# Kernel tuning notes

Measured on AMD Instinct MI355X. Metric: run time of the kernel, lower is better.

The kernel has to match this reference:

```python
"""Hybrid decoder block: parallel gated token mixers (sliding-window GQA with attention sinks + forgetting attention), squared-ReLU MLP channel mixer, pre-RMSNorm, final RMSNorm.

Inputs:
  x          (BATCH, SEQ, D_MODEL) float32 residual stream
  positions  (BATCH, SEQ) int32 token positions (rotary angles of the sliding-window mixer)
  per-layer parameters stacked on a leading DEPTH axis, final_norm (D_MODEL,)
Output:
  (BATCH, SEQ, D_MODEL) float32
"""
import jax, jax.numpy as jnp
from jax import lax
import numpy as np

D_MODEL = 2048
BATCH = 4
SEQ = 8192
DEPTH = 1

HEAD_DIM = 64
SWA_Q_HEADS = 16
SWA_KV_HEADS = 2
SWA_GROUP = SWA_Q_HEADS // SWA_KV_HEADS
WINDOW = 128
FOX_HEADS = 16
FOX_BLOCK = 128
D_FF = 4 * D_MODEL
ROPE_THETA = 10000.0
RMS_EPS = 1e-6

SWA_Q_W = SWA_Q_HEADS * HEAD_DIM
SWA_KV_W = SWA_KV_HEADS * HEAD_DIM
FOX_W = FOX_HEADS * HEAD_DIM
IN_WIDTHS = (SWA_Q_W, SWA_KV_W, SWA_KV_W, FOX_W, FOX_W, FOX_W, FOX_HEADS, D_MODEL, D_MODEL)
D_IN = sum(IN_WIDTHS)
IN_SPLITS = tuple(int(v) for v in np.cumsum(IN_WIDTHS)[:-1])


def rmsnorm(x, gain):
    xf = x.astype(jnp.float32)
    out = xf * lax.rsqrt(jnp.mean(xf * xf, axis=-1, keepdims=True) + RMS_EPS) * gain.astype(jnp.float32)
    return out.astype(x.dtype)


def apply_rope(t, positions):
    inv_freq = ROPE_THETA ** (-jnp.arange(0, HEAD_DIM, 2, dtype=jnp.float32) / HEAD_DIM)
    ang = positions.astype(jnp.float32)[..., None] * inv_freq
    cos = jnp.cos(ang)[:, :, None, :]
    sin = jnp.sin(ang)[:, :, None, :]
    tf = t.astype(jnp.float32)
    t1, t2 = tf[..., : HEAD_DIM // 2], tf[..., HEAD_DIM // 2:]
    out = jnp.concatenate([t1 * cos - t2 * sin, t2 * cos + t1 * sin], axis=-1)
    return out.astype(t.dtype)


def sliding_window_gqa_sinks(q, k, v, sinks):
    """Causal sliding-window GQA with per-head attention sinks, in banded blocks.
    q: (B, S, Hq, D); k, v: (B, S, Hkv, D); sinks: (Hq,). Returns (B, S, Hq*D)."""
    B, S = q.shape[0], q.shape[1]
    nb = S // WINDOW
    scale = HEAD_DIM ** -0.5
    qb = q.reshape(B, nb, WINDOW, SWA_KV_HEADS, SWA_GROUP, HEAD_DIM)
    kb = k.reshape(B, nb, WINDOW, SWA_KV_HEADS, HEAD_DIM)
    vb = v.reshape(B, nb, WINDOW, SWA_KV_HEADS, HEAD_DIM)
    pad = ((0, 0), (1, 0), (0, 0), (0, 0), (0, 0))
    kk = jnp.concatenate([jnp.pad(kb, pad)[:, :-1], kb], axis=2)
    vv = jnp.concatenate([jnp.pad(vb, pad)[:, :-1], vb], axis=2)
    logits = jnp.einsum('bnqhgd,bnkhd->bnhgqk', qb, kk).astype(jnp.float32) * scale
    blk = jnp.arange(nb)[:, None, None]
    qi = jnp.arange(WINDOW)[None, :, None] + WINDOW
    kj = jnp.arange(2 * WINDOW)[None, None, :]
    diff = qi - kj
    allowed = (diff >= 0) & (diff < WINDOW) & (blk * WINDOW + kj - WINDOW >= 0)
    logits = jnp.where(allowed[None, :, None, None], logits, -jnp.inf)
    sink_col = jnp.broadcast_to(
        sinks.astype(jnp.float32).reshape(SWA_KV_HEADS, SWA_GROUP)[None, None, :, :, None, None],
        logits.shape[:-1] + (1,))
    probs = jax.nn.softmax(jnp.concatenate([logits, sink_col], axis=-1), axis=-1)[..., :-1]
    out = jnp.einsum('bnhgqk,bnkhd->bnqhgd', probs.astype(v.dtype), vv)
    return out.reshape(B, S, SWA_Q_HEADS * HEAD_DIM)


def forgetting_attention(q, k, v, log_f):
    """Causal softmax attention with cumulative forget-gate bias (FoX), swept in query blocks.
    q, k, v: (B, S, H, D); log_f: (B, S, H) float32. Returns (B, S, H*D)."""
    B, S = q.shape[0], q.shape[1]
    nb = S // FOX_BLOCK
    scale = HEAD_DIM ** -0.5
    qh = jnp.transpose(q, (0, 2, 1, 3))
    kh = jnp.transpose(k, (0, 2, 1, 3))
    vh = jnp.transpose(v, (0, 2, 1, 3))
    c = jnp.cumsum(jnp.transpose(log_f, (0, 2, 1)), axis=-1)
    key_pos = jnp.arange(S)

    def block(i):
        start = i * FOX_BLOCK
        qi = lax.dynamic_slice_in_dim(qh, start, FOX_BLOCK, axis=2)
        ci = lax.dynamic_slice_in_dim(c, start, FOX_BLOCK, axis=2)
        logits = jnp.einsum('bhqd,bhkd->bhqk', qi, kh).astype(jnp.float32) * scale
        logits = logits + (ci[..., :, None] - c[..., None, :])
        qpos = start + jnp.arange(FOX_BLOCK)
        causal = key_pos[None, :] <= qpos[:, None]
        logits = jnp.where(causal[None, None], logits, -jnp.inf)
        probs = jax.nn.softmax(logits, axis=-1)
        return jnp.einsum('bhqk,bhkd->bhqd', probs.astype(vh.dtype), vh)

    out = lax.map(block, jnp.arange(nb))
    out = jnp.transpose(out, (1, 0, 3, 2, 4))
    return out.reshape(B, S, FOX_HEADS * HEAD_DIM)


def setup_inputs(seed: int = 0) -> dict:
    key = jax.random.key(seed)
    ks = jax.random.split(key, 14)
    f32 = jnp.float32
    x = jax.random.normal(ks[0], (BATCH, SEQ, D_MODEL), f32)
    positions = jnp.broadcast_to(jnp.arange(SEQ, dtype=jnp.int32)[None, :], (BATCH, SEQ))
    attn_norm = 1.0 + 0.05 * jax.random.normal(ks[1], (DEPTH, D_MODEL), f32)
    w_in = jax.random.normal(ks[2], (DEPTH, D_MODEL, D_IN), f32) * D_MODEL ** -0.5
    fox_f_bias = jax.random.uniform(ks[3], (DEPTH, FOX_HEADS), f32, 1.0, 6.0)
    swa_sinks = 0.5 * jax.random.normal(ks[4], (DEPTH, SWA_Q_HEADS), f32)
    w_branch_swa = jax.random.normal(ks[5], (DEPTH, SWA_Q_W, D_MODEL), f32) * SWA_Q_W ** -0.5
    w_branch_fox = jax.random.normal(ks[6], (DEPTH, FOX_W, D_MODEL), f32) * FOX_W ** -0.5
    w_out = jax.random.normal(ks[7], (DEPTH, D_MODEL, D_MODEL), f32) * D_MODEL ** -0.5
    mlp_norm = 1.0 + 0.05 * jax.random.normal(ks[8], (DEPTH, D_MODEL), f32)
    w_up = jax.random.normal(ks[9], (DEPTH, D_MODEL, D_FF), f32) * D_MODEL ** -0.5
    w_down = jax.random.normal(ks[10], (DEPTH, D_FF, D_MODEL), f32) * D_FF ** -0.5
    final_norm = 1.0 + 0.05 * jax.random.normal(ks[11], (D_MODEL,), f32)
    return {"x": x, "positions": positions, "attn_norm": attn_norm, "w_in": w_in,
            "fox_f_bias": fox_f_bias, "swa_sinks": swa_sinks, "w_branch_swa": w_branch_swa,
            "w_branch_fox": w_branch_fox, "w_out": w_out, "mlp_norm": mlp_norm,
            "w_up": w_up, "w_down": w_down, "final_norm": final_norm}


def reference(x, positions, attn_norm, w_in, fox_f_bias, swa_sinks, w_branch_swa,
              w_branch_fox, w_out, mlp_norm, w_up, w_down, final_norm):
    B, S = x.shape[0], x.shape[1]
    for l in range(DEPTH):
        h = rmsnorm(x, attn_norm[l])
        proj = jnp.einsum('bsd,de->bse', h, w_in[l])
        (a_q, a_k, a_v, f_q, f_k, f_v, f_logit, g_a, g_b) = jnp.split(proj, IN_SPLITS, axis=-1)
        a_q = apply_rope(a_q.reshape(B, S, SWA_Q_HEADS, HEAD_DIM), positions)
        a_k = apply_rope(a_k.reshape(B, S, SWA_KV_HEADS, HEAD_DIM), positions)
        a_v = a_v.reshape(B, S, SWA_KV_HEADS, HEAD_DIM)
        o_a = sliding_window_gqa_sinks(a_q, a_k, a_v, swa_sinks[l])
        log_f = jax.nn.log_sigmoid(f_logit.astype(jnp.float32) + fox_f_bias[l].astype(jnp.float32))
        o_b = forgetting_attention(f_q.reshape(B, S, FOX_HEADS, HEAD_DIM),
                                   f_k.reshape(B, S, FOX_HEADS, HEAD_DIM),
                                   f_v.reshape(B, S, FOX_HEADS, HEAD_DIM), log_f)
        merged = (jax.nn.sigmoid(g_a) * jnp.einsum('bse,ed->bsd', o_a, w_branch_swa[l])
                  + jax.nn.sigmoid(g_b) * jnp.einsum('bse,ed->bsd', o_b, w_branch_fox[l]))
        x = x + jnp.einsum('bsd,de->bse', merged, w_out[l])
        h = rmsnorm(x, mlp_norm[l])
        u = jax.nn.relu(jnp.einsum('bsd,df->bsf', h, w_up[l]))
        x = x + jnp.einsum('bsf,fd->bsd', u * u, w_down[l])
    return rmsnorm(x, final_norm)
```

## Files before the change

kernel.hip:

```cpp
#include <hip/hip_runtime.h>
#include <hip/hip_cooperative_groups.h>
#include <cstdio>
#include <cstdint>
namespace cg = cooperative_groups;

constexpr int BATCH = 4, SEQ = 8192, DM = 2048, M = BATCH * SEQ, DFF = 8192, NIN = 8704  , DIN = 8464;
constexpr float RMS_EPS = 1e-6f;
constexpr float LOG2E = 1.4426950408889634f;
constexpr float C2 = 0.125f * 1.4426950408889634f;

constexpr size_t MiB = 1u << 20;
constexpr size_t WS_CTL = 0, CTL_ZERO_BYTES = 1 * MiB;
constexpr size_t WS_WIN = 1 * MiB, WS_WBS = 35 * MiB, WS_WBF = 39 * MiB, WS_WOUT = 43 * MiB, WS_WUP = 51 * MiB, WS_WDN = 83 * MiB;
constexpr size_t WS_CS = 115 * MiB;
constexpr size_t WS_FL = 123 * MiB, WS_C = 125 * MiB;
constexpr size_t WS_FK = 128 * MiB, WS_FV = 192 * MiB, WS_X1B = 128 * MiB;
constexpr size_t WS_XN = 256 * MiB, WS_MG = 256 * MiB;
constexpr size_t WS_AQ = 384 * MiB, WS_FQ = 448 * MiB, WS_G = 512 * MiB;
constexpr size_t WS_U = 256 * MiB;
constexpr size_t WS_AK = 768 * MiB, WS_AV = 776 * MiB, WS_END = 784 * MiB;

namespace pg8 {
#define PG8_LAS __attribute__((address_space(3)))
typedef unsigned short bf16_t;
typedef short bf16x8 __attribute__((ext_vector_type(8)));
typedef float f32x4 __attribute__((ext_vector_type(4)));
typedef unsigned u32x4 __attribute__((ext_vector_type(4)));
typedef unsigned u32x2 __attribute__((ext_vector_type(2)));
constexpr int BM = 256, BK = 64, HALF = 128, HTB = HALF * BK * 2  , STAGE_BYTES = 8 * HTB, NXCD = 8, WGM = 8;

__host__ __device__ __forceinline__ int lds_byte(int r, int c) { const int st = (r >> 4) * 2 + (c >> 5), rr = r & 15, cc = c & 31, ob = rr * 64 + cc * 2; return st * 1024 + (ob ^ (((ob >> 9) & 1) << 5)); }
__host__ __device__ __forceinline__ void stage_rc(int b, int& R, int& C) { const int st = b / 1024, sb = b % 1024, swz = sb ^ (((sb >> 9) & 1) << 5); R = (st >> 1) * 16 + swz / 64; C = (st & 1) * 32 + (swz % 64) / 2; }
__host__ __device__ __forceinline__ int perm32(int rho) { const int n = rho >> 4, i = rho & 15; return 8 * (i >> 2) + 4 * n + (i & 3); }

struct Unit { int pm, pn, z; };
struct Gemm { const bf16_t* A0; const bf16_t* B0; const bf16_t* A1; const bf16_t* B1; int K; };

struct StaticOrder {
    int nM, nN, nwg, G, c;
    __host__ __device__ void init(int M_, int N_, int G_, int c_) { nM = M_ / BM; nN = N_ / BM; nwg = nM * nN; G = G_; c = c_; }
    __host__ __device__ bool next(int i, Unit& u) const {
        const long L = (long)i * G + c; if (L >= nwg) return false;
        int wgid = (int)L; { const int q = nwg / NXCD, r = nwg % NXCD, xcd = wgid % NXCD, off = wgid / NXCD; wgid = (xcd < r ? xcd * (q + 1) : r * (q + 1) + (xcd - r) * q) + off; }
        const int nig = WGM * nN, gid = wgid / nig, fm = gid * WGM, gsz = (nM - fm) < WGM ? (nM - fm) : WGM;
        u.pm = fm + ((wgid % nig) % gsz); u.pn = (wgid % nig) / gsz; u.z = 0; return true;
    }
};
struct PairOrder {
    StaticOrder s;
    __host__ __device__ bool next(int i, Unit& u) const { const bool ok = s.next(i >> 1, u); u.z = i & 1; return ok; }
};

__device__ __forceinline__ unsigned cvt_pk_bf16(float lo, float hi) { unsigned r; asm("v_cvt_pk_bf16_f32 %0, %1, %2" : "=v"(r) : "v"(lo), "v"(hi)); return r; }
__device__ __forceinline__ float bf_lo(unsigned w) { return __uint_as_float(w << 16); }
__device__ __forceinline__ float bf_hi(unsigned w) { return __uint_as_float(w & 0xffff0000u); }
__device__ __forceinline__ float sigmoidf_(float x) { return __builtin_amdgcn_rcpf(1.0f + __builtin_amdgcn_exp2f(-x * LOG2E)); }


struct EpiIn {
    static constexpr bool PERM = true;
    unsigned char* ws;
    __device__ __forceinline__ bool keep(const Unit&) const { return false; }
    __device__ __forceinline__ void operator()(f32x4 (&acc)[2][2][4][2], const Unit& u, int wr, int wc, int fr, int fq) const {
        const int pn = u.pn; const int row0 = u.pm * BM + wr * 64 + fr;
        if (pn <= 16) {
            size_t doff; int pitch, colbase; bool rope = false; float sc = 1.f;
            if (pn < 4) { doff = WS_AQ; pitch = 1024; colbase = (4 * pn + wc) * 64; rope = true; sc = C2; }
            else if (pn == 4) { if (wc < 2) { doff = WS_AK; pitch = 128; colbase = wc * 64; rope = true; } else { doff = WS_AV; pitch = 128; colbase = (wc - 2) * 64; } }
            else { const int t = pn - 5, seg = t >> 2, tin = t & 3; doff = WS_FQ; if (seg == 1) doff = WS_FK; if (seg == 2) doff = WS_FV; pitch = 1024; colbase = (4 * tin + wc) * 64; sc = seg == 0 ? C2 : 1.f; }
            bf16_t* dst = (bf16_t*)(ws + doff); const float* cs = (const float*)(ws + WS_CS);
#pragma unroll
            for (int ai = 0; ai < 2; ++ai)
#pragma unroll
// ... 316 lines not shown
  return max2f(__uint_as_float(rr[0]),__uint_as_float(rr[1]));
}
__device__ __forceinline__ void pv(f32x16*o,int vb,bf16x8 pa0,bf16x8 pa1,bf16x8 pa2,bf16x8 pa3){
  #pragma unroll
  for(int d0=0;d0<2;++d0){s16x4 lo[4],hi[4];
    #pragma unroll
    for(int ks=0;ks<4;++ks){
      asm volatile("ds_read_b64_tr_b16 %0,%1 offset:%c2":"=&v"(lo[ks]):"v"(vb),"i"(d0*4096+ks*1024):"memory");
      asm volatile("ds_read_b64_tr_b16 %0,%1 offset:%c2":"=&v"(hi[ks]):"v"(vb),"i"(d0*4096+ks*1024+512):"memory");}
    asm volatile("s_waitcnt lgkmcnt(0)":::"memory");SBAR();
    #define PK(k) (bf16x8){lo[k][0],lo[k][1],lo[k][2],lo[k][3],hi[k][0],hi[k][1],hi[k][2],hi[k][3]}
    o[d0]=__builtin_amdgcn_mfma_f32_32x32x16_bf16(pa0,PK(0),o[d0],0,0,0);
    o[d0]=__builtin_amdgcn_mfma_f32_32x32x16_bf16(pa1,PK(1),o[d0],0,0,0);
    o[d0]=__builtin_amdgcn_mfma_f32_32x32x16_bf16(pa2,PK(2),o[d0],0,0,0);
    o[d0]=__builtin_amdgcn_mfma_f32_32x32x16_bf16(pa3,PK(3),o[d0],0,0,0);
    #undef PK
  }
}

typedef __attribute__((address_space(3))) const f32x4v* lds_f4ptr;
__device__ __forceinline__ void fill_bias(f32x16&c0,f32x16&c1,lds_cptr cb,float negmh){
  #pragma unroll
  for(int g=0;g<4;++g){ const f32x4v v=*(lds_f4ptr)(cb+g*32), w=*(lds_f4ptr)(cb+128+g*32);
    #pragma unroll
    for(int i=0;i<4;++i){ c0[4*g+i]=negmh-v[i]; c1[4*g+i]=negmh-w[i]; } }
}
#ifndef ATTN_STORE16
#define ATTN_STORE16(p,v) (*(u32x4*)(p)=(v))
#endif
template<int THRL,bool FOX,int KP> __device__ __forceinline__ void attn_unit(int b,int h,int qb,const bf16*Q,const bf16*__restrict__ K,const bf16*__restrict__ V,bf16*O,const float*__restrict__ Cb,float sink2,char*shm){
  int tid_=threadIdx.x; asm volatile("":"+v"(tid_));
  const int tid=tid_,lane=tid&63,r32=lane&31,hi=lane>>5; const int wid=__builtin_amdgcn_readfirstlane(tid>>6);
  const long rowbase=(long)b*SEQ; const int q0=qb*QB;
  const bf16*Qw=Q+(rowbase+q0+wid*QBLK)*DM+h*D;
  const int kvh=FOX?h:(h>>3); const int T0=FOX?0:(qb==0?0:4*qb-2);
  const bf16*Kh=K+(rowbase+(long)T0*KVBLK)*KP+kvh*D,*Vh=V+(rowbase+(long)T0*KVBLK)*KP+kvh*D; const float*Cs=FOX?Cb+lane:nullptr;
  const unsigned lds0=(unsigned)(uintptr_t)shm;
  float*wsf=(float*)(shm+LDS_WS)+wid*64;
  const bf16*ksrc=Kh+(long)lane*KP+wid*8;
  const bf16*vsrc=Vh+(long)(16*(wid&3)+(lane>>2))*KP+(wid>>2)*32+(lane&3)*8;
  const unsigned kdst=lds0+LDS_K+wid*1024, vdst=lds0+LDS_V+wid*1024;
  #define DMA_K(t,slot) glds16(ksrc+(long)(t)*KVBLK*KP,(unsigned)__builtin_amdgcn_readfirstlane(kdst+(slot)))
  #define DMA_C(t) do{ if(FOX) glds4(Cs+(long)(t)*KVBLK,(unsigned)__builtin_amdgcn_readfirstlane(lds0+LDS_CB+(((t)&3)<<8))); }while(0)
  #define PREFILL(X0,X1,t) do{ if(FOX){ fill_bias(X0,X1,cb0+(((t)&3)<<8),-mhat); } else { _Pragma("unroll") for(int r=0;r<16;++r){X0[r]=-mhat;X1[r]=-mhat;} } }while(0)
  #define DMA_V(t,slot) glds16(vsrc+(long)(t)*KVBLK*KP,(unsigned)__builtin_amdgcn_readfirstlane(vdst+(slot)))
  const int vb0=(int)(lds0+LDS_V)+((lane>>4)&1)*32+(lane&3)*8+(4*hi+((lane&15)>>2))*64;
  const char*Kbase=shm+LDS_K; bf16x8 kf[8];
  const lds_cptr shm3=(lds_cptr)shm; const lds_cptr cb0=shm3+LDS_CB+hi*16; const lds_cptr kp0=shm3+LDS_K+hi*1024+r32*16; const lds_cptr vp0=shm3+LDS_V+((lane>>4)&1)*32+(lane&3)*8+(4*hi+((lane&15)>>2))*64;
  const int NT=FOX?(q0+QB)/KVBLK:(qb==0?4:6);
  DMA_K(0,0);DMA_C(0);DMA_V(0,0);DMA_K(1,SLOTB);DMA_C(1);
  bf16x8 qr[4];
  #pragma unroll
  for(int d0=0;d0<4;++d0)qr[d0]=*reinterpret_cast<const bf16x8*>(&Qw[(long)r32*DM+d0*16+hi*8]);
  float mhat=0.f,l_reg=0.f;f32x16 o[2];o[0]=f32x16{};o[1]=f32x16{};
  const int qrel=wid*QBLK+r32;
  #define CMASK(P0,P1,t) do{int jb_=(t)-(NT-4); if(!FOX||jb_>=0)cmask<!FOX>(P0,P1,jb_,qrel,hi);}while(0)
  bool resc=false;
  #define START(P0,P1) do{ float rm=rowmax(P0,P1); if(!FOX) rm=(rm==-INFINITY)?0.f:rm; resc=false; \
    { const float dl=rm; mhat=fadd_s(mhat,dl); \
      _Pragma("unroll") for(int r=0;r<16;++r){P0[r]=fsub_s(P0[r],dl);P1[r]=fsub_s(P1[r],dl);} } \
    _Pragma("unroll") for(int r=0;r<16;++r)P0[r]=__builtin_amdgcn_exp2f(P0[r]); }while(0)
  #define RESC() do{ if(resc){ asm volatile("s_waitcnt lgkmcnt(0)":::"memory"); \
      _Pragma("unroll") for(int d_=0;d_<2;++d_) _Pragma("unroll") for(int r=0;r<16;++r)o[d_][r]*=wsf[crow(r,hi)]; } }while(0)
  f32x16 pA0,pA1,pB0,pB1;
  int sl_prev=0,sl_cur=0,sl_next=SLOTB;
  #define ROT() do{sl_prev=sl_cur;sl_cur=sl_next;sl_next=(sl_next==(NSLOT-1)*SLOTB)?0:sl_next+SLOTB;}while(0)
  DMA_K(2,2*SLOTB);DMA_C(2);
  if(FOX){WAIT_BAR(5);}else{WAIT_BAR(3);}
  PREFILL(pA0,pA1,0); qkt(pA0,pA1,Kbase,qr,r32,hi);asm volatile("s_nop 15\n\ts_nop 7":"+v"(pA0),"+v"(pA1));CMASK(pA0,pA1,0);
  START(pA0,pA1);
  _Pragma("unroll") for(int r=0;r<16;++r)pA1[r]=__builtin_amdgcn_exp2f(pA1[r]);
  WAIT_BAR(0);
  DMA_K(3,0);DMA_C(3);DMA_V(1,SLOTB);
  ROT();
  kload8(kf,kp0+sl_cur);
  if(FOX){ WAIT_BAR(3); }else{ WAIT_BAR(2); }
  s16x4 vlo[NVB],vhi[NVB]; u32x4 pw0,pw1,pw2,pw3;
  #define PKW(P,B) cvtpk_s(P[B],P[B+1])
  #define PAF(k) __builtin_bit_cast(bf16x8,pw##k)
  #define VFR(j) (bf16x8){vlo[(j)%NVB][0],vlo[(j)%NVB][1],vlo[(j)%NVB][2],vlo[(j)%NVB][3],vhi[(j)%NVB][0],vhi[(j)%NVB][1],vhi[(j)%NVB][2],vhi[(j)%NVB][3]}
  #define PIN(x) asm volatile("":"+v"(x))
  #define MX3(a,b,c) __builtin_fmaxf(__builtin_fmaxf((a),(b)),(c))
  #define GAPA(MF,A0,A1,A2,A3,W0,W1,PW) do{ MF; sacc+=A0; sacc+=A1; sacc+=A2; sacc+=A3; PIN(sacc); W0; W1; PIN(PW); SBAR(); }while(0)
  #define EX(v) __builtin_amdgcn_exp2f(v)
  #define GAPB(MF,VR,X,B) do{ MF; VR; X[B]=EX(X[B]); X[B+1]=EX(X[B+1]); X[B+2]=EX(X[B+2]); X[B+3]=EX(X[B+3]); PIN(X); SBAR(); }while(0)
  #define VOFF(j) ((((j)&1)*4096)+(((j)>>1)*1024))
  #define VRD(j) do{ if((j)>=0&&(j)<8){ vlo[(j)%NVB]=vtr(vp_+VOFF(j)); vhi[(j)%NVB]=vtr(vp_+VOFF(j)+512); } }while(0)
  #define KRD(G,j) do{ if(G){ kload2(kf,kp0+sl_next,j); SBAR(); } }while(0)
  #define STEP(C0,C1,P0,P1,t,GK,GV,GL) do{ SBAR(); PREFILL(C0,C1,t); SBAR(); \
    const lds_cptr vp_=vp0+sl_prev; \
    VRD(0-(8-NVB)); SBAR(); float sacc=(P0[0]+P0[1]); \
    GAPA(C0=__builtin_amdgcn_mfma_f32_32x32x16_bf16(kf[0],qr[0],C0,0,0,0), P0[2],P0[3],P0[4],P0[5],     pw0[0]=PKW(P0,0), pw0[1]=PKW(P0,2), pw0); \
    VRD(1-(8-NVB)); SBAR(); GAPA(C1=__builtin_amdgcn_mfma_f32_32x32x16_bf16(kf[1],qr[0],C1,0,0,0), P0[6],P0[7],P0[8],P0[9],     pw0[2]=PKW(P0,4), pw0[3]=PKW(P0,6), pw0); \
    VRD(2-(8-NVB)); SBAR(); GAPA(C0=__builtin_amdgcn_mfma_f32_32x32x16_bf16(kf[2],qr[1],C0,0,0,0),   P0[10],P0[11],P0[12],P0[13], pw1[0]=PKW(P0,8), pw1[1]=PKW(P0,10), pw1); \
    VRD(3-(8-NVB)); SBAR(); GAPA(C1=__builtin_amdgcn_mfma_f32_32x32x16_bf16(kf[3],qr[1],C1,0,0,0),   P0[14],P0[15],P1[0],P1[1],   pw1[2]=PKW(P0,12),pw1[3]=PKW(P0,14), pw1); \
    VRD(4-(8-NVB)); SBAR(); GAPA(C0=__builtin_amdgcn_mfma_f32_32x32x16_bf16(kf[4],qr[2],C0,0,0,0),   P1[2],P1[3],P1[4],P1[5],     pw2[0]=PKW(P1,0), pw2[1]=PKW(P1,2), pw2); \
    VRD(5-(8-NVB)); SBAR(); GAPA(C1=__builtin_amdgcn_mfma_f32_32x32x16_bf16(kf[5],qr[2],C1,0,0,0),   P1[6],P1[7],P1[8],P1[9],     pw2[2]=PKW(P1,4), pw2[3]=PKW(P1,6), pw2); \
    VRD(6-(8-NVB)); SBAR(); GAPA(C0=__builtin_amdgcn_mfma_f32_32x32x16_bf16(kf[6],qr[3],C0,0,0,0),   P1[10],P1[11],P1[12],P1[13], pw3[0]=PKW(P1,8), pw3[1]=PKW(P1,10), pw3); \
    VRD(7-(8-NVB)); SBAR(); GAPA(C1=__builtin_amdgcn_mfma_f32_32x32x16_bf16(kf[7],qr[3],C1,0,0,0),   P1[14],P1[15],0.f,0.f,       pw3[2]=PKW(P1,12),pw3[3]=PKW(P1,14), pw3); \
    l_reg+=sacc; \
    if(GK){DMA_K((t)+3,sl_cur);DMA_C((t)+3);} if(GV){DMA_V((t)+1,sl_next);} \
    CMASK(C0,C1,t); \
    { float a=MX3(C0[0],C0[1],C1[0]),b=MX3(C0[2],C0[3],C1[1]); a=MX3(a,C1[2],C1[3]); \
      _Pragma("unroll") for(int r=4;r<16;r+=4){a=MX3(a,C0[r],C0[r+1]);b=MX3(b,C0[r+2],C0[r+3]);a=MX3(a,C1[r],C1[r+1]);b=MX3(b,C1[r+2],C1[r+3]);} \
      float rm=__builtin_fmaxf(a,b); { auto rr=__builtin_amdgcn_permlane32_swap(__float_as_uint(rm),__float_as_uint(rm),false,false); rm=__builtin_fmaxf(__uint_as_float(rr[0]),__uint_as_float(rr[1])); } \
      resc=false; \
      if(__builtin_expect(__any(rm>(float)THRL),0)){ const float dl=__builtin_fmaxf(rm,0.f); mhat+=dl; \
        _Pragma("unroll") for(int r=0;r<16;++r){C0[r]-=dl;C1[r]-=dl;} \
        const float f=__builtin_amdgcn_exp2f(-dl); l_reg*=f; if(hi==0)wsf[r32]=f; resc=true; } } \
    SBAR(); \
    GAPB(o[0]=__builtin_amdgcn_mfma_f32_32x32x16_bf16(PAF(0),VFR(0),o[0],0,0,0), VRD(0+NVB), C0,0); \
    GAPB(o[1]=__builtin_amdgcn_mfma_f32_32x32x16_bf16(PAF(0),VFR(1),o[1],0,0,0), VRD(1+NVB), C0,4); \
    KRD(GL,0); GAPB(o[0]=__builtin_amdgcn_mfma_f32_32x32x16_bf16(PAF(1),VFR(2),o[0],0,0,0), VRD(2+NVB), C0,8); \
    KRD(GL,1); GAPB(o[1]=__builtin_amdgcn_mfma_f32_32x32x16_bf16(PAF(1),VFR(3),o[1],0,0,0), VRD(3+NVB), C0,12); \
    KRD(GL,2); GAPB(o[0]=__builtin_amdgcn_mfma_f32_32x32x16_bf16(PAF(2),VFR(4),o[0],0,0,0), VRD(4+NVB), C1,0); \
    KRD(GL,3); GAPB(o[1]=__builtin_amdgcn_mfma_f32_32x32x16_bf16(PAF(2),VFR(5),o[1],0,0,0), VRD(5+NVB), C1,4); \
    GAPB(o[0]=__builtin_amdgcn_mfma_f32_32x32x16_bf16(PAF(3),VFR(6),o[0],0,0,0), VRD(6+NVB), C1,8); \
    GAPB(o[1]=__builtin_amdgcn_mfma_f32_32x32x16_bf16(PAF(3),VFR(7),o[1],0,0,0), VRD(7+NVB), C1,12); \
    }while(0)
  int t=1;
  #undef CMASK
  #define CMASK(P0,P1,t) do{}while(0)
  for(;t+5<NT;t+=2){
    STEP(pB0,pB1,pA0,pA1,t,true,true,true);     if(FOX){WAIT_BAR(3);}else{WAIT_BAR(2);} RESC(); ROT();
    STEP(pA0,pA1,pB0,pB1,t+1,true,true,true);   if(FOX){WAIT_BAR(3);}else{WAIT_BAR(2);} RESC(); ROT();
  }
  #undef CMASK
  #define CMASK(P0,P1,t) do{int jb_=(t)-(NT-4); if(!FOX||jb_>=0)cmask<!FOX>(P0,P1,jb_,qrel,hi);}while(0)
  #define ENDW(tt) do{ if((tt)+3<NT){ if(FOX){WAIT_BAR(3);}else{WAIT_BAR(2);} } else if((tt)+2<NT){WAIT_BAR(1);} else {WAIT_BAR(0);} }while(0)
  for(;t+1<NT;t+=2){
    STEP(pB0,pB1,pA0,pA1,t,(t+3<NT),(t+1<NT),(t+1<NT));       ENDW(t);   RESC(); ROT();
    STEP(pA0,pA1,pB0,pB1,t+1,(t+4<NT),(t+2<NT),(t+2<NT));     ENDW(t+1); RESC(); ROT();
  }
  STEP(pB0,pB1,pA0,pA1,NT-1,false,false,false); RESC();
  { float sacc=pB0[0]+pB0[1]; _Pragma("unroll") for(int r=2;r<16;++r)sacc+=pB0[r]; _Pragma("unroll") for(int r=0;r<16;++r)sacc+=pB1[r]; l_reg+=sacc;
    pw0=(u32x4){PKW(pB0,0),PKW(pB0,2),PKW(pB0,4),PKW(pB0,6)};pw1=(u32x4){PKW(pB0,8),PKW(pB0,10),PKW(pB0,12),PKW(pB0,14)};pw2=(u32x4){PKW(pB1,0),PKW(pB1,2),PKW(pB1,4),PKW(pB1,6)};pw3=(u32x4){PKW(pB1,8),PKW(pB1,10),PKW(pB1,12),PKW(pB1,14)};
    SBAR(); pv(o,vb0+sl_cur,PAF(0),PAF(1),PAF(2),PAF(3)); }
  #undef PKW
  #undef PAF
  #undef VFR
  #undef PIN
  #undef MX3
  #undef GAPA
  #undef GAPB
  #undef EX
  #undef VRD
  #undef VOFF
  #undef KRD
  #undef STEP
  #undef ENDW
  {auto rr=__builtin_amdgcn_permlane32_swap(__float_as_uint(l_reg),__float_as_uint(l_reg),false,false);l_reg=__uint_as_float(rr[0])+__uint_as_float(rr[1]);}
  if(!FOX) l_reg+=__builtin_amdgcn_exp2f(sink2-mhat);
  if(hi==0)wsf[32+r32]=l_reg;asm volatile("s_waitcnt lgkmcnt(0)":::"memory");
  float rli[16];
  #pragma unroll
  for(int r=0;r<16;++r)rli[r]=__builtin_amdgcn_rcpf(wsf[32+crow(r,hi)]);
  bf16*Ow=O+(rowbase+q0+wid*QBLK)*DM+h*D;
  { bf16*stg=(bf16*)(shm+LDS_OST)+wid*2048;
    #pragma unroll
    for(int r=0;r<16;++r){const int orow=crow(r,hi);
      #pragma unroll
      for(int d0=0;d0<2;++d0)stg[orow*64+d0*32+r32]=(bf16)(cvtpk_s(o[d0][r]*rli[r],0.f)&0xffffu);}
    asm volatile("s_waitcnt lgkmcnt(0)":::"memory");
    #pragma unroll
    for(int i=0;i<4;++i){const int row=i*8+(lane>>3),ch=lane&7; const u32x4 v=*(const u32x4*)(stg+row*64+ch*8); ATTN_STORE16(Ow+(long)row*DM+ch*8,v);} }
  asm volatile("s_waitcnt lgkmcnt(0)\n\ts_barrier":::"memory");
  #undef DMA_K
  #undef DMA_V
  #undef DMA_C
  #undef PREFILL
  #undef CMASK
  #undef START
  #undef RESC
  #undef ROT
}
constexpr int ATTN_LDS_BYTES=LDS_BYTES;
#undef SBAR
#undef WAIT_BAR
}

#ifndef NAIVE_SWA
#define NAIVE_SWA 0
#endif
#ifndef NAIVE_FOX
#define NAIVE_FOX 0
#endif
#define LAS __attribute__((address_space(3)))
typedef unsigned short bf16;
typedef float f32x4 __attribute__((ext_vector_type(4)));
typedef unsigned v4u __attribute__((ext_vector_type(4)));
typedef unsigned v2u __attribute__((ext_vector_type(2)));
constexpr int NWAVES = 8;
constexpr int RING_BYTES = 131072, LDS_BYTES = 147456;

__device__ __forceinline__ float wave_sum(float v) {
#pragma unroll
    for (int o = 1; o < 64; o <<= 1) v += __shfl_xor(v, o);
    return v;
}
#define LDS_WAIT() asm volatile("s_waitcnt lgkmcnt(0)" ::: "memory")

__device__ __forceinline__ void tr_item(const float* W, int K, int N, bf16* WT, int dst_row0, int src_col0, int nvalid, int kb, const float* kscale, LAS float* scr, int lane) {
    const int k0 = 64 * kb, c = lane & 31;
#pragma unroll 8
    for (int i = 0; i < 32; ++i) { const int kk = 2 * i + (lane >> 5); float v = 0.f; if (c < nvalid) v = W[(size_t)(k0 + kk) * N + src_col0 + c]; if (kscale) v *= kscale[k0 + kk]; scr[kk * 33 + c] = v; }
    LDS_WAIT(); asm volatile("" ::: "memory");
    const int ch = lane & 7;
#pragma unroll
    for (int j = 0; j < 4; ++j) { const int n = (lane >> 3) + 8 * j; const LAS float* s = scr + (8 * ch) * 33 + n;
        v4u o; o.x = pg8::cvt_pk_bf16(s[0 * 33], s[1 * 33]); o.y = pg8::cvt_pk_bf16(s[2 * 33], s[3 * 33]); o.z = pg8::cvt_pk_bf16(s[4 * 33], s[5 * 33]); o.w = pg8::cvt_pk_bf16(s[6 * 33], s[7 * 33]);
        *(v4u*)(WT + (size_t)(dst_row0 + n) * K + k0 + 8 * ch) = o; }
    LDS_WAIT(); asm volatile("" ::: "memory");
}
__device__ __forceinline__ void win_map(int db, int& src, int& nv) {
    const int pn = db >> 3, bj = (db >> 2) & 1, wc = db & 3; nv = 32;
    if (pn < 4) src = (4 * pn + wc) * 64 + 32 * bj;
    else if (pn == 4) src = (wc < 2 ? 1024 + wc * 64 : 1152 + (wc - 2) * 64) + 32 * bj;
    else if (pn < 17) { const int t = pn - 5; src = 1280 + (t >> 2) * 1024 + (4 * (t & 3) + wc) * 64 + 32 * bj; }
    else if (pn < 33) src = 4368 + (db - 136) * 32;
    else { src = 4352; nv = (db == 264) ? 16 : 0; }
}

struct Args { const float* x; const int* pos; const float* attn_norm; const float* w_in; const float* fbias; const float* sinks; const float* w_bs; const float* w_bf;
              const float* w_out; const float* mlp_norm; const float* w_up; const float* w_dn; const float* final_norm; float* out; unsigned char* ws; };

__device__ __forceinline__ void rms_row_to_bf16(const float* xrow, const float* gain, bf16* orow, int lane) {
    const f32x4* xr = (const f32x4*)xrow + lane; f32x4 v[8]; float s = 0.f;
#pragma unroll
    for (int j = 0; j < 8; ++j) { v[j] = xr[64 * j]; s += (v[j].x * v[j].x + v[j].y * v[j].y) + (v[j].z * v[j].z + v[j].w * v[j].w); }
    const float rstd = __builtin_amdgcn_rsqf(wave_sum(s) * (1.f / DM) + RMS_EPS);
    const f32x4* gr = (const f32x4*)gain + lane; v2u* o8 = (v2u*)orow + lane;
#pragma unroll
    for (int j = 0; j < 8; ++j) { const f32x4 g = gr[64 * j]; v2u w; w.x = pg8::cvt_pk_bf16(v[j].x * rstd * g.x, v[j].y * rstd * g.y); w.y = pg8::cvt_pk_bf16(v[j].z * rstd * g.z, v[j].w * rstd * g.w); o8[64 * j] = w; }
}

__device__ __forceinline__ void p0_prologue(const Args& a, LAS unsigned char* lds, int vcu, int G, int wave, int lane) {
    unsigned char* ws = a.ws;
    LAS float* scr = (LAS float*)(lds + wave * 16384);
    const int gw = vcu * NWAVES + wave, NGW = G * NWAVES;
    constexpr int I_IN = (NIN / 32) * (DM / 64), I_BS = (DM / 32) * (1024 / 64), I_OUT = (DM / 32) * (DM / 64), I_UP = (DFF / 32) * (DM / 64), I_DN = (DM / 32) * (DFF / 64);
    constexpr int NITEMS = I_IN + 2 * I_BS + I_OUT + I_UP + I_DN;
    for (int it = gw; it < NITEMS; it += NGW) {
        int r = it;
        if (r < I_IN) { const int db = r / (DM / 64), kb = r % (DM / 64); int src, nv; win_map(db, src, nv); tr_item(a.w_in, DM, DIN, (bf16*)(ws + WS_WIN), db * 32, src, nv, kb, nullptr, scr, lane); continue; } r -= I_IN;
        if (r < I_BS) { const int db = r / 16, kb = r % 16; tr_item(a.w_bs, 1024, DM, (bf16*)(ws + WS_WBS), db * 32, db * 32, 32, kb, nullptr, scr, lane); continue; } r -= I_BS;
        if (r < I_BS) { const int db = r / 16, kb = r % 16; tr_item(a.w_bf, 1024, DM, (bf16*)(ws + WS_WBF), db * 32, db * 32, 32, kb, nullptr, scr, lane); continue; } r -= I_BS;
        if (r < I_OUT) { const int db = r / 32, kb = r % 32; tr_item(a.w_out, DM, DM, (bf16*)(ws + WS_WOUT), db * 32, db * 32, 32, kb, nullptr, scr, lane); continue; } r -= I_OUT;
        if (r < I_UP) { const int db = r / 32, kb = r % 32; tr_item(a.w_up, DM, DFF, (bf16*)(ws + WS_WUP), db * 32, db * 32, 32, kb, a.mlp_norm, scr, lane); continue; } r -= I_UP;
        { const int db = r / 128, kb = r % 128; tr_item(a.w_dn, DFF, DM, (bf16*)(ws + WS_WDN), db * 32, db * 32, 32, kb, nullptr, scr, lane); }
    }
    for (int m = gw; m < M; m += NGW) rms_row_to_bf16(a.x + (size_t)m * DM, a.attn_norm, (bf16*)(ws + WS_XN) + (size_t)m * DM, lane);
    float* cs = (float*)(ws + WS_CS);
    for (int e = gw * 64 + lane; e < M * 32; e += NGW * 64) {
        const int tok = e >> 5, i = e & 31;
        const float inv_freq = powf(10000.0f, -(float)(2 * i) / 64.0f);
        const float ang = (float)a.pos[tok] * inv_freq;
        double rev = (double)ang * 0.15915494309189535; rev -= floor(rev);
        const float rf = (float)rev;
        cs[e] = __builtin_amdgcn_cosf(rf); cs[(size_t)M * 32 + e] = __builtin_amdgcn_sinf(rf);
    }
}

__device__ __forceinline__ void cumsum_unit(const Args& a, int bh, LAS unsigned char* lds) {
    const float* FL = (const float*)(a.ws + WS_FL); float* Cp = (float*)(a.ws + WS_C);
    LAS double* sh = (LAS double*)lds;
    const int b = bh >> 4, h = bh & 15, tid = threadIdx.x, s0 = tid * 16; const float fb = a.fbias[h];
    float ls[16]; double run = 0.0;
#pragma unroll
    for (int i = 0; i < 16; ++i) { const float z = FL[(size_t)(b * SEQ + s0 + i) * 16 + h] + fb; const float v = fminf(z, 0.f) - log1pf(expf(-fabsf(z))); ls[i] = v; run += (double)v; }
    sh[tid] = run; __syncthreads();
    double pre = 0.0; for (int k = 0; k < tid; ++k) pre += sh[k];
#pragma unroll
    for (int i = 0; i < 16; ++i) { pre += (double)ls[i]; Cp[(size_t)bh * SEQ + s0 + i] = (float)(pre * 1.4426950408889634); }
    __syncthreads();
}

__device__ __forceinline__ void naive_swa_unit(const Args& a, int unit) {
    const bf16* AQ = (const bf16*)(a.ws + WS_AQ); const bf16* AK = (const bf16*)(a.ws + WS_AK); const bf16* AV = (const bf16*)(a.ws + WS_AV); bf16* OA = (bf16*)(a.ws + WS_AQ);
    const int tid = threadIdx.x, head = tid & 15, tok = unit * 32 + (tid >> 4), b = tok / SEQ, s = tok % SEQ, kvh = head >> 3;
    float q[64], o[64]; float m = -INFINITY, l = 0.f;
    { const v4u* qp = (const v4u*)(AQ + (size_t)tok * 1024 + head * 64);
#pragma unroll
      for (int c = 0; c < 8; ++c) { const v4u w = qp[c];
#pragma unroll
          for (int e = 0; e < 4; ++e) { q[8 * c + 2 * e] = pg8::bf_lo(w[e]); q[8 * c + 2 * e + 1] = pg8::bf_hi(w[e]); } } }
#pragma unroll
    for (int d = 0; d < 64; ++d) o[d] = 0.f;
    for (int i = 0; i < 128; ++i) {
        const int j = s - i; const bool valid = j >= 0; const int jj = valid ? j : 0;
        const v4u* kp = (const v4u*)(AK + (size_t)(b * SEQ + jj) * 128 + kvh * 64); const v4u* vp = (const v4u*)(AV + (size_t)(b * SEQ + jj) * 128 + kvh * 64);
        float dot = 0.f;
#pragma unroll
        for (int c = 0; c < 8; ++c) { const v4u w = kp[c];
#pragma unroll
            for (int e = 0; e < 4; ++e) { dot += q[8 * c + 2 * e] * pg8::bf_lo(w[e]); dot += q[8 * c + 2 * e + 1] * pg8::bf_hi(w[e]); } }
        const float lg = valid ? dot : -INFINITY;
        const float mn = fmaxf(m, lg), al = __builtin_amdgcn_exp2f(m - mn), p = __builtin_amdgcn_exp2f(lg - mn);
        l = l * al + p; m = mn;
#pragma unroll
        for (int c = 0; c < 8; ++c) { const v4u w = vp[c];
#pragma unroll
            for (int e = 0; e < 4; ++e) { o[8 * c + 2 * e] = o[8 * c + 2 * e] * al + p * pg8::bf_lo(w[e]); o[8 * c + 2 * e + 1] = o[8 * c + 2 * e + 1] * al + p * pg8::bf_hi(w[e]); } }
    }
    { const float sk = a.sinks[head] * LOG2E; const float m2 = fmaxf(m, sk), al = __builtin_amdgcn_exp2f(m - m2); l = l * al + __builtin_amdgcn_exp2f(sk - m2);
      const float rl = al / l;
      v4u* op = (v4u*)(OA + (size_t)tok * 1024 + head * 64);
#pragma unroll
      for (int c = 0; c < 8; ++c) { v4u w;
#pragma unroll
          for (int e = 0; e < 4; ++e) w[e] = pg8::cvt_pk_bf16(o[8 * c + 2 * e] * rl, o[8 * c + 2 * e + 1] * rl);
          op[c] = w; } }
}
__device__ __forceinline__ void naive_fox_unit(const Args& a, int bh, int qblk) {
    const bf16* FQ = (const bf16*)(a.ws + WS_FQ); const bf16* FK = (const bf16*)(a.ws + WS_FK); const bf16* FV = (const bf16*)(a.ws + WS_FV); bf16* OB = (bf16*)(a.ws + WS_FQ);
    const float* Cp = (const float*)(a.ws + WS_C) + (size_t)bh * SEQ;
    const int tid = threadIdx.x, b = bh >> 4, h = bh & 15, s = qblk * 512 + tid; const size_t tok = (size_t)b * SEQ + s;
    float q[64], o[64]; float m = -INFINITY, l = 0.f;
    { const v4u* qp = (const v4u*)(FQ + tok * 1024 + h * 64);
#pragma unroll
      for (int c = 0; c < 8; ++c) { const v4u w = qp[c];
#pragma unroll
          for (int e = 0; e < 4; ++e) { q[8 * c + 2 * e] = pg8::bf_lo(w[e]); q[8 * c + 2 * e + 1] = pg8::bf_hi(w[e]); } } }
#pragma unroll
    for (int d = 0; d < 64; ++d) o[d] = 0.f;
    const float cq = Cp[s];
    const int jend = __builtin_amdgcn_readfirstlane(qblk * 512 + (tid | 63));
    for (int j = 0; j <= jend; ++j) {
        const v4u* kp = (const v4u*)(FK + ((size_t)b * SEQ + j) * 1024 + h * 64); const v4u* vp = (const v4u*)(FV + ((size_t)b * SEQ + j) * 1024 + h * 64);
        float dot = 0.f;
#pragma unroll
        for (int c = 0; c < 8; ++c) { const v4u w = kp[c];
#pragma unroll
            for (int e = 0; e < 4; ++e) { dot += q[8 * c + 2 * e] * pg8::bf_lo(w[e]); dot += q[8 * c + 2 * e + 1] * pg8::bf_hi(w[e]); } }
        float lg = dot + (cq - Cp[j]); lg = (j <= s) ? lg : -INFINITY;
        const float mn = fmaxf(m, lg), al = __builtin_amdgcn_exp2f(m - mn), p = __builtin_amdgcn_exp2f(lg - mn);
        l = l * al + p; m = mn;
#pragma unroll
        for (int c = 0; c < 8; ++c) { const v4u w = vp[c];
#pragma unroll
            for (int e = 0; e < 4; ++e) { o[8 * c + 2 * e] = o[8 * c + 2 * e] * al + p * pg8::bf_lo(w[e]); o[8 * c + 2 * e + 1] = o[8 * c + 2 * e + 1] * al + p * pg8::bf_hi(w[e]); } }
    }
    { const float rl = 1.0f / l; v4u* op = (v4u*)(OB + tok * 1024 + h * 64);
#pragma unroll
      for (int c = 0; c < 8; ++c) { v4u w;
#pragma unroll
          for (int e = 0; e < 4; ++e) w[e] = pg8::cvt_pk_bf16(o[8 * c + 2 * e] * rl, o[8 * c + 2 * e + 1] * rl);
          op[c] = w; } }
}

__global__ void __launch_bounds__(NWAVES * 64, 2) mega_fwd(Args a) {
    extern __shared__ __attribute__((aligned(16))) unsigned char lds_raw[];
    LAS unsigned char* lds = (LAS unsigned char*)lds_raw;
    cg::grid_group grid = cg::this_grid();
    int tid_ = threadIdx.x; asm volatile("" : "+v"(tid_));
    const int tid = tid_, lane = tid & 63, wave = __builtin_amdgcn_readfirstlane(tid >> 6);
    const int G = gridDim.x, bx = blockIdx.x, vcu = (G % 8 == 0) ? (bx % 8) * (G / 8) + bx / 8 : bx;
    unsigned char* ws = a.ws;
    float* SS1 = (float*)(ws + WS_CTL); float* SS2 = SS1 + M;
#define GRID_SYNC() do { __threadfence(); grid.sync(); __threadfence(); } while (0)

    p0_prologue(a, lds, vcu, G, wave, lane);
    GRID_SYNC();

    {
        pg8::Gemm g{(const bf16*)(ws + WS_XN), (const bf16*)(ws + WS_WIN), nullptr, nullptr, DM};
        pg8::StaticOrder S; S.init(M, NIN, G, bx);
        pg8::EpiIn E{ws};
        pg8::gemm_phase<pg8::EpiIn, pg8::StaticOrder, true, true>(lds, g, S, E);
    }
    GRID_SYNC();

    for (int u = bx; u < 64; u += G) cumsum_unit(a, u, lds);
#if NAIVE_SWA
    for (int u = bx; u < M / 32; u += G) naive_swa_unit(a, u);
#else
    for (int u = vcu; u < 2048; u += G) { const int bh = u >> 5, qb = u & 31, b_ = bh >> 4, h_ = bh & 15;
        attn_body::attn_unit<8, false, 128>(b_, h_, qb, (const bf16*)(ws + WS_AQ), (const bf16*)(ws + WS_AK), (const bf16*)(ws + WS_AV), (bf16*)(ws + WS_AQ), nullptr, a.sinks[h_] * LOG2E, (char*)lds_raw); }
#endif
    GRID_SYNC();

#if NAIVE_FOX
    for (int u = bx; u < 1024; u += G) { const int r = u >> 6, i = r >> 2, hi4 = r & 3, qblk = (i & 1) ? 4 * i + 3 - hi4 : 4 * i + hi4; naive_fox_unit(a, u & 63, qblk); }
#else
    for (int e = vcu; e < 2048; e += G) { const int cuv = e & 255, i = e >> 8, bh = (cuv >> 3) + 32 * (i >> 2), s_ = cuv & 7, k_ = i & 3, qb = k_ == 0 ? s_ : (k_ == 1 ? 15 - s_ : (k_ == 2 ? 16 + s_ : 31 - s_));
        attn_body::attn_unit<8, true, 1024>(bh >> 4, bh & 15, qb, (const bf16*)(ws + WS_FQ), (const bf16*)(ws + WS_FK), (const bf16*)(ws + WS_FV), (bf16*)(ws + WS_FQ), (const float*)(ws + WS_C) + (size_t)bh * SEQ, 0.f, (char*)lds_raw); }
#endif
    GRID_SYNC();

    {
        pg8::Gemm g{(const bf16*)(ws + WS_AQ), (const bf16*)(ws + WS_WBS), (const bf16*)(ws + WS_FQ), (const bf16*)(ws + WS_WBF), 1024};
        pg8::PairOrder S; S.s.init(M, DM, G, bx);
        pg8::EpiBranch E{(const bf16*)(ws + WS_G), (bf16*)(ws + WS_MG)};
        pg8::gemm_phase<pg8::EpiBranch, pg8::PairOrder, true, true>(lds, g, S, E);
    }
    GRID_SYNC();

    {
        pg8::Gemm g{(const bf16*)(ws + WS_MG), (const bf16*)(ws + WS_WOUT), nullptr, nullptr, DM};
        pg8::StaticOrder S; S.init(M, DM, G, bx);
        pg8::EpiRes<true> E{a.x, a.out, (bf16*)(ws + WS_X1B), SS1};
        pg8::gemm_phase<pg8::EpiRes<true>, pg8::StaticOrder, true, true>(lds, g, S, E);
    }
    GRID_SYNC();

    {
        pg8::Gemm g{(const bf16*)(ws + WS_X1B), (const bf16*)(ws + WS_WUP), nullptr, nullptr, DM};
        pg8::StaticOrder S; S.init(M, DFF, G, bx);
        pg8::EpiUp E{SS1, (bf16*)(ws + WS_U)};
        pg8::gemm_phase<pg8::EpiUp, pg8::StaticOrder, true, true>(lds, g, S, E);
    }
    GRID_SYNC();

    {
        pg8::Gemm g{(const bf16*)(ws + WS_U), (const bf16*)(ws + WS_WDN), nullptr, nullptr, DFF};
        pg8::StaticOrder S; S.init(M, DM, G, bx);
        pg8::EpiRes<false> E{a.out, a.out, nullptr, SS2};
        pg8::gemm_phase<pg8::EpiRes<false>, pg8::StaticOrder, true, true>(lds, g, S, E);
    }
    GRID_SYNC();

    {
        const int gw = vcu * NWAVES + wave, NGW = G * NWAVES;
        for (int m = gw; m < M; m += NGW) {
            const float rstd = __builtin_amdgcn_rsqf(SS2[m] * (1.f / DM) + RMS_EPS);
            f32x4* xr = (f32x4*)(a.out + (size_t)m * DM) + lane; const f32x4* gr = (const f32x4*)a.final_norm + lane;
#pragma unroll
            for (int j = 0; j < 8; ++j) { const f32x4 v = xr[64 * j], g = gr[64 * j]; xr[64 * j] = v * rstd * g; }
        }
    }
}

extern "C" void kernel_launch(void* const* d_in, const int* in_sizes, int n_in, void* d_out, int out_size, void* d_ws, size_t ws_size, hipStream_t stream) {
    static int grid = 0;
    if (grid == 0) {
        if (n_in != 13 || in_sizes[0] != M * DM || out_size != M * DM || ws_size < WS_END) { fprintf(stderr, "kernel_launch: unexpected shapes (n_in %d, in0 %d, out %d, ws %zu)\n", n_in, n_in > 0 ? in_sizes[0] : -1, out_size, ws_size); grid = -1; return; }
        int dev = 0, cus = 0, per_cu = 0;
        if (hipGetDevice(&dev) != hipSuccess || hipDeviceGetAttribute(&cus, hipDeviceAttributeMultiprocessorCount, dev) != hipSuccess) { grid = -1; return; }
        if (hipFuncSetAttribute((const void*)mega_fwd, hipFuncAttributeMaxDynamicSharedMemorySize, LDS_BYTES) != hipSuccess) { fprintf(stderr, "kernel_launch: hipFuncSetAttribute failed\n"); grid = -1; return; }
        if (hipOccupancyMaxActiveBlocksPerMultiprocessor(&per_cu, (const void*)mega_fwd, NWAVES * 64, LDS_BYTES) != hipSuccess || per_cu < 1) { fprintf(stderr, "kernel_launch: occupancy query says %d\n", per_cu); per_cu = 1; }
        (void)hipGetLastError();
        grid = cus * 1;
    }
    if (grid < 0) return;
    (void)hipMemsetAsync((char*)d_ws + WS_CTL, 0, CTL_ZERO_BYTES, stream);
    Args a{};
    a.x = (const float*)d_in[0]; a.pos = (const int*)d_in[1]; a.attn_norm = (const float*)d_in[2]; a.w_in = (const float*)d_in[3]; a.fbias = (const float*)d_in[4]; a.sinks = (const float*)d_in[5];
    a.w_bs = (const float*)d_in[6]; a.w_bf = (const float*)d_in[7]; a.w_out = (const float*)d_in[8]; a.mlp_norm = (const float*)d_in[9]; a.w_up = (const float*)d_in[10]; a.w_dn = (const float*)d_in[11];
    a.final_norm = (const float*)d_in[12]; a.out = (float*)d_out; a.ws = (unsigned char*)d_ws;
    void* kargs[] = {&a};
    const hipError_t le = hipLaunchCooperativeKernel((const void*)mega_fwd, dim3(grid), dim3(NWAVES * 64), kargs, LDS_BYTES, stream);
    if (le != hipSuccess) fprintf(stderr, "kernel_launch: cooperative launch failed: %s (grid %d)\n", hipGetErrorString(le), grid);
}
```

Measured before the change: 5.461 ms.

## Separate attention outputs, move score prefill off the critical path, lighten grid sync

Attention outputs now go to dedicated OA/OB buffers instead of overwriting the Q buffers, so output writes no longer alias the inputs. The forgetting-attention running max starts from the cumulative bias, and the start clamps the row max at zero. The next tile's score prefill is moved to the end of each step instead of the start. The grid barrier swaps its thread fences for a waitcnt drain. REP_PHASE loops are added to repeat single phases for timing; they default to one pass. The lighter barrier relies on waitcnt plus grid.sync being enough for cross-block visibility.

```diff
diff --git a/kernel.hip b/kernel.hip
--- a/kernel.hip
+++ b/kernel.hip
@@ -18,7 +18,7 @@
 constexpr size_t WS_XN = 256 * MiB, WS_MG = 256 * MiB;
 constexpr size_t WS_AQ = 384 * MiB, WS_FQ = 448 * MiB, WS_G = 512 * MiB;
 constexpr size_t WS_U = 256 * MiB;
-constexpr size_t WS_AK = 768 * MiB, WS_AV = 776 * MiB, WS_END = 784 * MiB;
+constexpr size_t WS_AK = 768 * MiB, WS_AV = 776 * MiB, WS_OA = 784 * MiB, WS_OB = 848 * MiB, WS_END = 912 * MiB;
 
 namespace pg8 {
 #define PG8_LAS __attribute__((address_space(3)))
@@ -441,11 +441,11 @@
   bf16x8 qr[4];
   #pragma unroll
   for(int d0=0;d0<4;++d0)qr[d0]=*reinterpret_cast<const bf16x8*>(&Qw[(long)r32*DM+d0*16+hi*8]);
-  float mhat=0.f,l_reg=0.f;f32x16 o[2];o[0]=f32x16{};o[1]=f32x16{};
+  float mhat=FOX?-Cb[q0+wid*QBLK+r32]:0.f,l_reg=0.f;    f32x16 o[2];o[0]=f32x16{};o[1]=f32x16{};
   const int qrel=wid*QBLK+r32;
   #define CMASK(P0,P1,t) do{int jb_=(t)-(NT-4); if(!FOX||jb_>=0)cmask<!FOX>(P0,P1,jb_,qrel,hi);}while(0)
   bool resc=false;
-  #define START(P0,P1) do{ float rm=rowmax(P0,P1); if(!FOX) rm=(rm==-INFINITY)?0.f:rm; resc=false; \
+  #define START(P0,P1) do{ float rm=__builtin_fmaxf(rowmax(P0,P1),0.f); resc=false;     \
     { const float dl=rm; mhat=fadd_s(mhat,dl); \
       _Pragma("unroll") for(int r=0;r<16;++r){P0[r]=fsub_s(P0[r],dl);P1[r]=fsub_s(P1[r],dl);} } \
     _Pragma("unroll") for(int r=0;r<16;++r)P0[r]=__builtin_amdgcn_exp2f(P0[r]); }while(0)
@@ -463,7 +463,7 @@
   DMA_K(3,0);DMA_C(3);DMA_V(1,SLOTB);
   ROT();
   kload8(kf,kp0+sl_cur);
-  if(FOX){ WAIT_BAR(3); }else{ WAIT_BAR(2); }
+  PREFILL(pB0,pB1,1); if(FOX){ WAIT_BAR(3); }else{ WAIT_BAR(2); }
   s16x4 vlo[NVB],vhi[NVB]; u32x4 pw0,pw1,pw2,pw3;
   #define PKW(P,B) cvtpk_s(P[B],P[B+1])
   #define PAF(k) __builtin_bit_cast(bf16x8,pw##k)
@@ -476,7 +476,7 @@
   #define VOFF(j) ((((j)&1)*4096)+(((j)>>1)*1024))
   #define VRD(j) do{ if((j)>=0&&(j)<8){ vlo[(j)%NVB]=vtr(vp_+VOFF(j)); vhi[(j)%NVB]=vtr(vp_+VOFF(j)+512); } }while(0)
   #define KRD(G,j) do{ if(G){ kload2(kf,kp0+sl_next,j); SBAR(); } }while(0)
-  #define STEP(C0,C1,P0,P1,t,GK,GV,GL) do{ SBAR(); PREFILL(C0,C1,t); SBAR(); \
+  #define STEP(C0,C1,P0,P1,t,GK,GV,GL) do{ SBAR(); \
     const lds_cptr vp_=vp0+sl_prev; \
     VRD(0-(8-NVB)); SBAR(); float sacc=(P0[0]+P0[1]); \
     GAPA(C0=__builtin_amdgcn_mfma_f32_32x32x16_bf16(kf[0],qr[0],C0,0,0,0), P0[2],P0[3],P0[4],P0[5],     pw0[0]=PKW(P0,0), pw0[1]=PKW(P0,2), pw0); \
@@ -506,6 +506,7 @@
     KRD(GL,3); GAPB(o[1]=__builtin_amdgcn_mfma_f32_32x32x16_bf16(PAF(2),VFR(5),o[1],0,0,0), VRD(5+NVB), C1,4); \
     GAPB(o[0]=__builtin_amdgcn_mfma_f32_32x32x16_bf16(PAF(3),VFR(6),o[0],0,0,0), VRD(6+NVB), C1,8); \
     GAPB(o[1]=__builtin_amdgcn_mfma_f32_32x32x16_bf16(PAF(3),VFR(7),o[1],0,0,0), VRD(7+NVB), C1,12); \
+    if(GL){ PREFILL(P0,P1,(t)+1); } \
     }while(0)
   int t=1;
   #undef CMASK
@@ -568,6 +569,9 @@
 #undef WAIT_BAR
 }
 
+#ifndef REP_PHASE
+#define REP_PHASE 0
+#endif
 #ifndef NAIVE_SWA
 #define NAIVE_SWA 0
 #endif
@@ -665,7 +669,7 @@
 }
 
 __device__ __forceinline__ void naive_swa_unit(const Args& a, int unit) {
-    const bf16* AQ = (const bf16*)(a.ws + WS_AQ); const bf16* AK = (const bf16*)(a.ws + WS_AK); const bf16* AV = (const bf16*)(a.ws + WS_AV); bf16* OA = (bf16*)(a.ws + WS_AQ);
+    const bf16* AQ = (const bf16*)(a.ws + WS_AQ); const bf16* AK = (const bf16*)(a.ws + WS_AK); const bf16* AV = (const bf16*)(a.ws + WS_AV); bf16* OA = (bf16*)(a.ws + WS_OA);
     const int tid = threadIdx.x, head = tid & 15, tok = unit * 32 + (tid >> 4), b = tok / SEQ, s = tok % SEQ, kvh = head >> 3;
     float q[64], o[64]; float m = -INFINITY, l = 0.f;
     { const v4u* qp = (const v4u*)(AQ + (size_t)tok * 1024 + head * 64);
@@ -701,7 +705,7 @@
           op[c] = w; } }
 }
 __device__ __forceinline__ void naive_fox_unit(const Args& a, int bh, int qblk) {
-    const bf16* FQ = (const bf16*)(a.ws + WS_FQ); const bf16* FK = (const bf16*)(a.ws + WS_FK); const bf16* FV = (const bf16*)(a.ws + WS_FV); bf16* OB = (bf16*)(a.ws + WS_FQ);
+    const bf16* FQ = (const bf16*)(a.ws + WS_FQ); const bf16* FK = (const bf16*)(a.ws + WS_FK); const bf16* FV = (const bf16*)(a.ws + WS_FV); bf16* OB = (bf16*)(a.ws + WS_OB);
     const float* Cp = (const float*)(a.ws + WS_C) + (size_t)bh * SEQ;
     const int tid = threadIdx.x, b = bh >> 4, h = bh & 15, s = qblk * 512 + tid; const size_t tok = (size_t)b * SEQ + s;
     float q[64], o[64]; float m = -INFINITY, l = 0.f;
@@ -746,16 +750,16 @@
     const int G = gridDim.x, bx = blockIdx.x, vcu = (G % 8 == 0) ? (bx % 8) * (G / 8) + bx / 8 : bx;
     unsigned char* ws = a.ws;
     float* SS1 = (float*)(ws + WS_CTL); float* SS2 = SS1 + M;
-#define GRID_SYNC() do { __threadfence(); grid.sync(); __threadfence(); } while (0)
-
-    p0_prologue(a, lds, vcu, G, wave, lane);
+#define GRID_SYNC() do { asm volatile("s_waitcnt vmcnt(0) lgkmcnt(0)" ::: "memory"); grid.sync(); } while (0)
+
+    for (int rp_ = 0; rp_ < (REP_PHASE == 100 ? 2 : 1); ++rp_) { p0_prologue(a, lds, vcu, G, wave, lane); __syncthreads(); }
     GRID_SYNC();
 
     {
         pg8::Gemm g{(const bf16*)(ws + WS_XN), (const bf16*)(ws + WS_WIN), nullptr, nullptr, DM};
         pg8::StaticOrder S; S.init(M, NIN, G, bx);
         pg8::EpiIn E{ws};
-        pg8::gemm_phase<pg8::EpiIn, pg8::StaticOrder, true, true>(lds, g, S, E);
+        for (int rp_ = 0; rp_ < (REP_PHASE == 1 ? 2 : 1); ++rp_) pg8::gemm_phase<pg8::EpiIn, pg8::StaticOrder, true, true>(lds, g, S, E);
     }
     GRID_SYNC();
 
@@ -763,24 +767,26 @@
 #if NAIVE_SWA
     for (int u = bx; u < M / 32; u += G) naive_swa_unit(a, u);
 #else
+    for (int rp_ = 0; rp_ < (REP_PHASE == 2 ? 2 : 1); ++rp_)
     for (int u = vcu; u < 2048; u += G) { const int bh = u >> 5, qb = u & 31, b_ = bh >> 4, h_ = bh & 15;
-        attn_body::attn_unit<8, false, 128>(b_, h_, qb, (const bf16*)(ws + WS_AQ), (const bf16*)(ws + WS_AK), (const bf16*)(ws + WS_AV), (bf16*)(ws + WS_AQ), nullptr, a.sinks[h_] * LOG2E, (char*)lds_raw); }
+        attn_body::attn_unit<8, false, 128>(b_, h_, qb, (const bf16*)(ws + WS_AQ), (const bf16*)(ws + WS_AK), (const bf16*)(ws + WS_AV), (bf16*)(ws + WS_OA), nullptr, a.sinks[h_] * LOG2E, (char*)lds_raw); }
 #endif
     GRID_SYNC();
 
 #if NAIVE_FOX
     for (int u = bx; u < 1024; u += G) { const int r = u >> 6, i = r >> 2, hi4 = r & 3, qblk = (i & 1) ? 4 * i + 3 - hi4 : 4 * i + hi4; naive_fox_unit(a, u & 63, qblk); }
 #else
+    for (int rp_ = 0; rp_ < (REP_PHASE == 3 ? 2 : 1); ++rp_)
     for (int e = vcu; e < 2048; e += G) { const int cuv = e & 255, i = e >> 8, bh = (cuv >> 3) + 32 * (i >> 2), s_ = cuv & 7, k_ = i & 3, qb = k_ == 0 ? s_ : (k_ == 1 ? 15 - s_ : (k_ == 2 ? 16 + s_ : 31 - s_));
-        attn_body::attn_unit<8, true, 1024>(bh >> 4, bh & 15, qb, (const bf16*)(ws + WS_FQ), (const bf16*)(ws + WS_FK), (const bf16*)(ws + WS_FV), (bf16*)(ws + WS_FQ), (const float*)(ws + WS_C) + (size_t)bh * SEQ, 0.f, (char*)lds_raw); }
+        attn_body::attn_unit<8, true, 1024>(bh >> 4, bh & 15, qb, (const bf16*)(ws + WS_FQ), (const bf16*)(ws + WS_FK), (const bf16*)(ws + WS_FV), (bf16*)(ws + WS_OB), (const float*)(ws + WS_C) + (size_t)bh * SEQ, 0.f, (char*)lds_raw); }
 #endif
     GRID_SYNC();
 
     {
-        pg8::Gemm g{(const bf16*)(ws + WS_AQ), (const bf16*)(ws + WS_WBS), (const bf16*)(ws + WS_FQ), (const bf16*)(ws + WS_WBF), 1024};
+        pg8::Gemm g{(const bf16*)(ws + WS_OA), (const bf16*)(ws + WS_WBS), (const bf16*)(ws + WS_OB), (const bf16*)(ws + WS_WBF), 1024};
         pg8::PairOrder S; S.s.init(M, DM, G, bx);
         pg8::EpiBranch E{(const bf16*)(ws + WS_G), (bf16*)(ws + WS_MG)};
-        pg8::gemm_phase<pg8::EpiBranch, pg8::PairOrder, true, true>(lds, g, S, E);
+        for (int rp_ = 0; rp_ < (REP_PHASE == 4 ? 2 : 1); ++rp_) pg8::gemm_phase<pg8::EpiBranch, pg8::PairOrder, true, true>(lds, g, S, E);
     }
     GRID_SYNC();
 
@@ -796,7 +802,7 @@
         pg8::Gemm g{(const bf16*)(ws + WS_X1B), (const bf16*)(ws + WS_WUP), nullptr, nullptr, DM};
         pg8::StaticOrder S; S.init(M, DFF, G, bx);
         pg8::EpiUp E{SS1, (bf16*)(ws + WS_U)};
-        pg8::gemm_phase<pg8::EpiUp, pg8::StaticOrder, true, true>(lds, g, S, E);
+        for (int rp_ = 0; rp_ < (REP_PHASE == 6 ? 2 : 1); ++rp_) pg8::gemm_phase<pg8::EpiUp, pg8::StaticOrder, true, true>(lds, g, S, E);
     }
     GRID_SYNC();
 
```

Measured after the change: 4.743 ms. 1.15x faster.
